# Kernel optimization log

Hardware: AMD Instinct MI355X
Metric: run time of the kernel (lower is better)

Reference implementation:

```python
import math
import jax, jax.numpy as jnp
from jax import lax

D_MODEL = 1024
BATCH = 1
SEQ = 16384
DEPTH = 4
DEC_BATCH = 16
DEC_SEQ = 64
PAST_LEN = 4096

CHUNK = 64
Q_BLOCK = 128
MIX_WIDTH = D_MODEL
GLA_WIDTH = MIX_WIDTH // 2
GLA_HEADS = 4
GLA_DV = GLA_WIDTH // GLA_HEADS
GLA_DK = GLA_DV // 2
GLA_GATE_RANK = 16
GLA_GATE_NORMALIZER = 16.0
DIFF_WIDTH = MIX_WIDTH - GLA_WIDTH
DIFF_HEADS = 4
DIFF_DV = DIFF_WIDTH // DIFF_HEADS
DIFF_HEAD_DIM = DIFF_DV // 2
DIFF_KDIM = 2 * DIFF_HEAD_DIM
T5_BUCKETS = 32
T5_MAX_DIST = 128
D_FF = ((8 * D_MODEL // 3 + 255) // 256) * 256
NEG_INF = -1e30
RMS_EPS = 1e-6
IN_SPLITS = (GLA_HEADS * GLA_DK, GLA_HEADS * GLA_DK, GLA_WIDTH, GLA_WIDTH, GLA_GATE_RANK,
             DIFF_HEADS * DIFF_KDIM, DIFF_HEADS * DIFF_KDIM, DIFF_WIDTH)
D_IN = 2 * GLA_HEADS * GLA_DK + 2 * GLA_WIDTH + GLA_GATE_RANK + 2 * DIFF_HEADS * DIFF_KDIM + DIFF_WIDTH


def split_points():
    pts, acc = [], 0
    for s in IN_SPLITS[:-1]:
        acc += s
        pts.append(acc)
    return pts


def rmsnorm(x, g):
    xf = x.astype(jnp.float32)
    y = xf * lax.rsqrt(jnp.mean(xf * xf, axis=-1, keepdims=True) + RMS_EPS)
    return (y * g.astype(jnp.float32)).astype(x.dtype)


def t5_bucket(rel):
    nb = T5_BUCKETS // 2
    max_exact = nb // 2
    ret = jnp.where(rel > 0, nb, 0)
    n = jnp.abs(rel)
    nf = jnp.maximum(n, 1).astype(jnp.float32)
    large = max_exact + (jnp.log(nf / max_exact) / math.log(T5_MAX_DIST / max_exact)
                         * (nb - max_exact)).astype(jnp.int32)
    large = jnp.minimum(large, nb - 1)
    return ret + jnp.where(n < max_exact, n, large)


def gla_chunk(S, q, k, v, log_a):
    L = q.shape[1]
    b = jnp.cumsum(log_a.astype(jnp.float32), axis=1)
    causal = jnp.tril(jnp.ones((L, L), dtype=bool))
    rel = b[:, :, None] - b[:, None, :]
    decay = jnp.exp(jnp.where(causal[None, :, :, None, None], rel, NEG_INF))
    scores = jnp.einsum('bthd,bshd,btshd->bhts', q, k, decay)
    o_intra = jnp.einsum('bhts,bshv->bthv', scores, v)
    o_inter = jnp.einsum('bthd,bhdv->bthv', q * jnp.exp(b), S)
    b_last = b[:, -1]
    k_dec = k * jnp.exp(b_last[:, None] - b)
    S_new = jnp.exp(b_last)[..., None] * S + jnp.einsum('bshd,bshv->bhdv', k_dec, v)
    return S_new.astype(S.dtype), (o_intra + o_inter).astype(jnp.float32)


def gla_prompt(q, k, v, log_a):
    B, T = q.shape[:2]
    n = T // CHUNK

    def to_chunks(a):
        return jnp.moveaxis(a.reshape(B, n, CHUNK, *a.shape[2:]), 1, 0)

    S0 = jnp.zeros((B, GLA_HEADS, GLA_DK, GLA_DV), jnp.float32)
    S_fin, o = lax.scan(lambda S, c: gla_chunk(S, *c), S0,
                        (to_chunks(q), to_chunks(k), to_chunks(v), to_chunks(log_a)))
    o = jnp.moveaxis(o, 0, 1).reshape(B, T, GLA_HEADS, GLA_DV)
    return o, S_fin


def diff_attend(q, k, v, qpos, kpos, lam, rel_bias):
    logits = jnp.einsum('bqhmd,bkhmd->bhmqk', q, k).astype(jnp.float32) * (DIFF_HEAD_DIM ** -0.5)
    bias = jnp.transpose(rel_bias[t5_bucket(kpos[None, :] - qpos[:, None])].astype(jnp.float32), (2, 0, 1))
    allowed = (kpos[None, :] // CHUNK) <= (qpos[:, None] // CHUNK)
    logits = jnp.where(allowed, logits + bias[None, :, None], NEG_INF)
    p = jax.nn.softmax(logits, axis=-1)
    a = p[:, :, 0] - lam * p[:, :, 1]
    return jnp.einsum('bhqk,bkhv->bqhv', a, v.astype(jnp.float32))


def diff_prompt(q, k, v, lam, rel_bias):
    B, T = q.shape[:2]
    nb = T // Q_BLOCK
    qb = jnp.moveaxis(q.reshape(B, nb, Q_BLOCK, *q.shape[2:]), 1, 0)
    starts = jnp.arange(nb, dtype=jnp.int32) * Q_BLOCK
    kpos = jnp.arange(T, dtype=jnp.int32)

    def block(args):
        qblk, s = args
        return diff_attend(qblk, k, v, s + jnp.arange(Q_BLOCK, dtype=jnp.int32), kpos, lam, rel_bias)

    o = lax.map(block, (qb, starts))
    return jnp.moveaxis(o, 0, 1).reshape(B, T, DIFF_HEADS, DIFF_DV)


def run_trunk(x, past_k, past_v, gla_state, w_in, gla_w_alpha2, gla_b_alpha, gla_norm_g,
              diff_lambda, diff_norm_g, w_out, norm_mix_g, norm_ffn_g, w_ffn_in, w_ffn_out,
              final_norm_g, rel_bias):
    B, T, _ = x.shape
    new_k, new_v, new_s = [], [], []
    for l in range(DEPTH):
        xn = rmsnorm(x, norm_mix_g[l])
        gq, gk, gv, gg, glr, dq, dk, dv = jnp.split(xn @ w_in[l], split_points(), axis=-1)
        q = gq.reshape(B, T, GLA_HEADS, GLA_DK) * (GLA_DK ** -0.5)
        k = gk.reshape(B, T, GLA_HEADS, GLA_DK)
        v = gv.reshape(B, T, GLA_HEADS, GLA_DV)
        z = (glr @ gla_w_alpha2[l] + gla_b_alpha[l]).astype(jnp.float32)
        log_a = (jax.nn.log_sigmoid(z) / GLA_GATE_NORMALIZER).reshape(B, T, GLA_HEADS, GLA_DK)
        if gla_state is None:
            o_gla, s_fin = gla_prompt(q, k, v, log_a)
        else:
            s_fin, o_gla = gla_chunk(gla_state[l], q, k, v, log_a)
        o_gla = rmsnorm(o_gla, gla_norm_g[l]).reshape(B, T, GLA_WIDTH) * jax.nn.silu(gg.astype(jnp.float32))
        lam_init = 0.8 - 0.6 * math.exp(-0.3 * l)
        lp = diff_lambda[l].astype(jnp.float32)
        lam = jnp.exp(jnp.sum(lp[0] * lp[1])) - jnp.exp(jnp.sum(lp[2] * lp[3])) + lam_init
        qd = dq.reshape(B, T, DIFF_HEADS, 2, DIFF_HEAD_DIM)
        kd = dk.reshape(B, T, DIFF_HEADS, 2, DIFF_HEAD_DIM)
        vd = dv.reshape(B, T, DIFF_HEADS, DIFF_DV)
        if past_k is None:
            o_diff = diff_prompt(qd, kd, vd, lam, rel_bias)
        else:
            P = past_k.shape[2]
            k_all = jnp.concatenate([past_k[l].reshape(B, P, DIFF_HEADS, 2, DIFF_HEAD_DIM), kd], axis=1)
            v_all = jnp.concatenate([past_v[l], vd], axis=1)
            qpos = P + jnp.arange(T, dtype=jnp.int32)
            kpos = jnp.arange(P + T, dtype=jnp.int32)
            o_diff = diff_attend(qd, k_all, v_all, qpos, kpos, lam, rel_bias)
        o_diff = rmsnorm(o_diff, diff_norm_g[l]).reshape(B, T, DIFF_WIDTH) * (1.0 - lam_init)
        x = x + jnp.concatenate([o_gla, o_diff], axis=-1).astype(x.dtype) @ w_out[l]
        hn = rmsnorm(x, norm_ffn_g[l])
        gate, up = jnp.split(hn @ w_ffn_in[l], 2, axis=-1)
        x = x + (jax.nn.silu(gate) * up) @ w_ffn_out[l]
        new_k.append(dk.reshape(B, T, DIFF_HEADS, DIFF_KDIM))
        new_v.append(vd)
        new_s.append(s_fin)
    y = rmsnorm(x, final_norm_g)
    return y, jnp.stack(new_k), jnp.stack(new_v), jnp.stack(new_s)


def setup_inputs(seed: int = 0) -> dict:
    key = jax.random.key(seed)
    ks = jax.random.split(key, 18)
    f32 = jnp.float32

    def nrm(k, shape, scale):
        return jax.random.normal(k, shape, f32) * scale

    return {
        'x_prompt': nrm(ks[0], (BATCH, SEQ, D_MODEL), 1.0),
        'x_sample': nrm(ks[1], (DEC_BATCH, DEC_SEQ, D_MODEL), 1.0),
        'cache_diff_k': nrm(ks[2], (DEPTH, DEC_BATCH, PAST_LEN, DIFF_HEADS, DIFF_KDIM), 1.0),
        'cache_diff_v': nrm(ks[3], (DEPTH, DEC_BATCH, PAST_LEN, DIFF_HEADS, DIFF_DV), 1.0),
        'state_gla': nrm(ks[4], (DEPTH, DEC_BATCH, GLA_HEADS, GLA_DK, GLA_DV), 0.5),
        'w_in': nrm(ks[5], (DEPTH, D_MODEL, D_IN), D_MODEL ** -0.5),
        'gla_w_alpha2': nrm(ks[6], (DEPTH, GLA_GATE_RANK, GLA_HEADS * GLA_DK), GLA_GATE_RANK ** -0.5),
        'gla_b_alpha': nrm(ks[7], (DEPTH, GLA_HEADS * GLA_DK), 0.1),
        'gla_norm_g': 1.0 + nrm(ks[8], (DEPTH, GLA_DV), 0.02),
        'diff_lambda': nrm(ks[9], (DEPTH, 4, DIFF_HEAD_DIM), 0.1),
        'diff_norm_g': 1.0 + nrm(ks[10], (DEPTH, DIFF_DV), 0.02),
        'w_out': nrm(ks[11], (DEPTH, MIX_WIDTH, D_MODEL), MIX_WIDTH ** -0.5),
        'norm_mix_g': 1.0 + nrm(ks[12], (DEPTH, D_MODEL), 0.02),
        'norm_ffn_g': 1.0 + nrm(ks[13], (DEPTH, D_MODEL), 0.02),
        'w_ffn_in': nrm(ks[14], (DEPTH, D_MODEL, 2 * D_FF), D_MODEL ** -0.5),
        'w_ffn_out': nrm(ks[15], (DEPTH, D_FF, D_MODEL), D_FF ** -0.5),
        'final_norm_g': 1.0 + nrm(ks[16], (D_MODEL,), 0.02),
        'rel_bias': nrm(ks[17], (T5_BUCKETS, DIFF_HEADS), 0.5),
    }


def reference(x_prompt, x_sample, cache_diff_k, cache_diff_v, state_gla, w_in, gla_w_alpha2,
              gla_b_alpha, gla_norm_g, diff_lambda, diff_norm_g, w_out, norm_mix_g, norm_ffn_g,
              w_ffn_in, w_ffn_out, final_norm_g, rel_bias):
    y_prompt, new_k_prompt, new_v_prompt, new_gla_prompt = run_trunk(
        x_prompt, None, None, None, w_in, gla_w_alpha2, gla_b_alpha, gla_norm_g, diff_lambda,
        diff_norm_g, w_out, norm_mix_g, norm_ffn_g, w_ffn_in, w_ffn_out, final_norm_g, rel_bias)
    y_sample, new_k_sample, new_v_sample, new_gla_sample = run_trunk(
        x_sample, cache_diff_k, cache_diff_v, state_gla, w_in, gla_w_alpha2, gla_b_alpha, gla_norm_g,
        diff_lambda, diff_norm_g, w_out, norm_mix_g, norm_ffn_g, w_ffn_in, w_ffn_out, final_norm_g, rel_bias)
    return (y_prompt, y_sample, new_k_prompt, new_v_prompt, new_gla_prompt,
            new_k_sample, new_v_sample, new_gla_sample)
```

## Files before the change

### kernel.hip

```cpp
#include <hip/hip_runtime.h>
#include <cstdio>
#include <cstdint>
namespace pg8 {
#define PG8_LAS __attribute__((address_space(3)))
typedef unsigned short bf16_t;
typedef short bf16x8 __attribute__((ext_vector_type(8)));
typedef float f32x4 __attribute__((ext_vector_type(4)));
typedef unsigned u32x4 __attribute__((ext_vector_type(4)));
constexpr int BM = 256, BK = 64, HALF = 128, HTB = HALF * BK * 2  , STAGE_BYTES = 8 * HTB, NXCD = 8, WGM = 8;

__host__ __device__ __forceinline__ int lds_byte(int r, int c) { const int st = (r >> 4) * 2 + (c >> 5), rr = r & 15, cc = c & 31, ob = rr * 64 + cc * 2; return st * 1024 + (ob ^ (((ob >> 9) & 1) << 5)); }
__host__ __device__ __forceinline__ void stage_rc(int b, int& R, int& C) { const int st = b / 1024, sb = b % 1024, swz = sb ^ (((sb >> 9) & 1) << 5); R = (st >> 1) * 16 + swz / 64; C = (st & 1) * 32 + (swz % 64) / 2; }
__host__ __device__ __forceinline__ int perm32(int rho) { const int n = rho >> 4, i = rho & 15; return 8 * (i >> 2) + 4 * n + (i & 3); }

struct Unit { int pm, pn; };
struct Gemm { const bf16_t* A; const bf16_t* Bt; int M, N, K; };

struct StaticOrder {
    int nM, nN, nwg, G, c;
    __host__ __device__ void init(int M, int N, int G_, int c_) { nM = M / BM; nN = N / BM; nwg = nM * nN; G = G_; c = c_; }
    __host__ __device__ bool next(int i, Unit& u) const {
        const long L = (long)i * G + c; if (L >= nwg) return false;
        int wgid = (int)L; { const int q = nwg / NXCD, r = nwg % NXCD, xcd = wgid % NXCD, off = wgid / NXCD; wgid = (xcd < r ? xcd * (q + 1) : r * (q + 1) + (xcd - r) * q) + off; }
        const int nig = WGM * nN, gid = wgid / nig, fm = gid * WGM, gsz = (nM - fm) < WGM ? (nM - fm) : WGM;
// ... 16 lines not shown
constexpr int PROMPT_ROWS = 16384;

struct EpiIn {
    static constexpr bool PERM = true, AFTER_DRAIN = false;
    unsigned char* ws; float* out; int layer;
    size_t act_off, loga_off;
    const PG8_LAS float* rstd;
    __device__ __forceinline__ void operator()(const f32x4 (&acc)[2][2][4][2], const Unit& u, int wr, int wc, int fr, int fq, int ui) const {
        const int row0 = u.pm * BM + wr * 64 + fr; const int pn = u.pn; const int cl0 = wc * 32 + 8 * fq;
        float* fo = nullptr; int fld = 512;
        if (pn == 2) { fo = (float*)(ws + loga_off) + (size_t)row0 * 256 + cl0; fld = 256; }
        else if (pn >= 9) { const bool samp = (u.pm >= PROMPT_ROWS / BM); const bool isv = (pn >= 11);
            const size_t b = samp ? (isv ? (size_t)87162880 : (size_t)85065728) + (size_t)layer * 524288 : (isv ? (size_t)51380224 : (size_t)17825792) + (size_t)layer * 8388608;
            fo = out + b + (size_t)(row0 - (samp ? PROMPT_ROWS : 0)) * 512 + ((pn - 9) & 1) * 256 + cl0; }
        bf16_t* ab = (bf16_t*)(ws + act_off) + (size_t)row0 * IN_N + pn * BM + cl0;
#pragma unroll
        for (int ai = 0; ai < 2; ++ai)
#pragma unroll
            for (int m = 0; m < 4; ++m) { const size_t ro = (size_t)(ai * HALF + m * 16);
                const float rs = rstd[ui * BM + wr * 64 + fr + ai * HALF + m * 16];
#pragma unroll
                for (int bj = 0; bj < 2; ++bj) { f32x4 v0 = acc[ai][bj][m][0] * rs, v1 = acc[ai][bj][m][1] * rs;
                    u32x4 w; w.x = cvt_pk_bf16(v0[0], v0[1]); w.y = cvt_pk_bf16(v0[2], v0[3]); w.z = cvt_pk_bf16(v1[0], v1[1]); w.w = cvt_pk_bf16(v1[2], v1[3]);
                    *(u32x4*)(ab + ro * IN_N + bj * HALF) = w;
                    if (fo) { *(f32x4*)(fo + ro * fld + bj * HALF) = v0; *(f32x4*)(fo + ro * fld + bj * HALF + 4) = v1; } } }
    }
};

struct EpiSwi {
    static constexpr bool PERM = true, AFTER_DRAIN = false;
    bf16_t* H; int ldh; const PG8_LAS float* rstd;
    __device__ __forceinline__ void operator()(const f32x4 (&acc)[2][2][4][2], const Unit& u, int wr, int wc, int fr, int fq, int ui) const {
        const int row0 = u.pm * BM + wr * 64 + fr; bf16_t* hb = H + (size_t)row0 * ldh + u.pn * HALF + wc * 32 + 8 * fq;
#pragma unroll
        for (int ai = 0; ai < 2; ++ai)
// ... 283 lines not shown
};
__device__ __forceinline__ int grid_n() { return (int)gridDim.x; }
__device__ __forceinline__ int vcu_id() { const int G = (int)gridDim.x, bx = (int)blockIdx.x; return (G % 8 == 0) ? (bx % 8) * (G / 8) + bx / 8 : bx; }
__device__ __forceinline__ int fresh_tid() { int t = threadIdx.x; asm volatile("" : "+v"(t)); return t; }

__device__ __forceinline__ void tr_store(LAS float* scr, bf16* WT, int K, int dstrow0, int k0, int lane) {
    LDS_WAIT(); asm volatile("" ::: "memory");
    const int c = lane & 7;
#pragma unroll
    for (int j = 0; j < 4; ++j) { const int n = (lane >> 3) + 8 * j; const LAS float* s = scr + (8 * c) * 33 + n;
        v4u o; o.x = pk2(s[0 * 33], s[1 * 33]); o.y = pk2(s[2 * 33], s[3 * 33]); o.z = pk2(s[4 * 33], s[5 * 33]); o.w = pk2(s[6 * 33], s[7 * 33]);
        *(GAS v4u*)(WT + (size_t)(dstrow0 + n) * K + k0 + 8 * c) = o; }
    LDS_WAIT(); asm volatile("" ::: "memory");
}
__device__ __forceinline__ void tr_item(const float* W, int ld, int K, int srccol0, bf16* WT, int dstrow0, int k0, LAS float* scr, int lane, const float* gk) {
#pragma unroll 16
    for (int i = 0; i < 32; ++i) { const int kk = 2 * i + (lane >> 5); float v = W[(size_t)(k0 + kk) * ld + srccol0 + (lane & 31)]; if (gk) v *= gk[k0 + kk]; scr[kk * 33 + (lane & 31)] = v; }
    tr_store(scr, WT, K, dstrow0, k0, lane);
}
__device__ __forceinline__ void tr_item_z(const float* Win, const float* a2, int n0z, bf16* WT, int k0, LAS float* scr, int lane, const float* gk) {
    float av[16];
#pragma unroll
    for (int r = 0; r < 16; ++r) av[r] = a2[r * 256 + n0z + (lane & 31)];
#pragma unroll 8
    for (int i = 0; i < 32; ++i) { const int kk = 2 * i + (lane >> 5); const float* wr_ = Win + (size_t)(k0 + kk) * WIN_ORIG + 1536; float s = 0.f;
#pragma unroll
        for (int r = 0; r < 16; ++r) s = fmaf(wr_[r], av[r], s);
        scr[kk * 33 + (lane & 31)] = s * gk[k0 + kk]; }
    tr_store(scr, WT, DM, 512 + n0z, k0, lane);
}

struct Args { const float* in[18]; float* out; unsigned char* ws; };
constexpr int PTAB_OFF = MISC_OFF + 128;
__device__ __forceinline__ const float* inp(const Frame& F, int i) {
    const volatile LAS unsigned* t = (const volatile LAS unsigned*)(F.lds + PTAB_OFF) + 2 * i;
    const unsigned lo = __builtin_amdgcn_readfirstlane(t[0]), hi = __builtin_amdgcn_readfirstlane(t[1]);
    return (const float*)(((unsigned long long)hi << 32) | lo);
}
__device__ __forceinline__ float* outp(const Frame& F) { return (float*)inp(F, 18); }
__device__ __forceinline__ unsigned char* wsp(const Frame& F) { return (unsigned char*)inp(F, 19); }

__device__ __forceinline__ void p0_prologue(Frame& F) {
    const int tid_ = fresh_tid(), lane_ = tid_ & 63, wave_ = __builtin_amdgcn_readfirstlane(tid_ >> 6);
    LAS float* scr = (LAS float*)(F.lds + RING_OFF + wave_ * 16384);
    const int gw = vcu_id() * NWAVES + wave_, NGW = grid_n() * NWAVES;
    constexpr int I_IN = 16 * 104, I_OUT = 16 * 32, I_F1 = 16 * 176, I_F2 = 44 * 32, I_L = I_IN + I_OUT + I_F1 + I_F2;
    for (int it = gw; it < DEPTH * I_L; it += NGW) {
        const int l = it / I_L; int r = it % I_L;
        unsigned char* wl = wsp(F) + WS_W + (size_t)l * W_LAYER;
        if (r < I_IN) { const int kb = r / 104, nb = r % 104, n0 = 32 * nb; const float* W = inp(F, 5) + (size_t)l * DM * WIN_ORIG;
// ... 43 lines not shown
        for (int j = 0; j < 4; ++j) o[64 * j] = v[j] * rstd * gv[j];
    }
}

constexpr int RSTD_OFF = MISC_OFF + 512;
static_assert(RSTD_OFF + 8 * 256 * 4 <= LDS_BYTES, "rstd table");
__device__ __forceinline__ void rstd_prepass(Frame& F, const pg8::StaticOrder& S, const float* rsq) {
    const int tid_ = fresh_tid(); LAS float* tab = (LAS float*)(F.lds + RSTD_OFF);
    for (int idx = tid_; idx < 8 * 256; idx += NWAVES * 64) { pg8::Unit u; if (!S.next(idx >> 8, u)) break; tab[idx] = pg8::row_rstd(rsq, u.pm * 256 + (idx & 255)); }
    __syncthreads();
}

namespace att {
typedef float f32x8 __attribute__((ext_vector_type(8)));
typedef unsigned u32x4 __attribute__((ext_vector_type(4)));
constexpr float SCALE = 0.125f, THR = 8.f;
constexpr int SHM_V = 16384, SHM_K = 16384;
constexpr int OFF_V = 0, OFF_K = 2 * SHM_V;
constexpr int RK = 0, RV = 3 * SHM_K;
constexpr int OFF_WS = 6 * SHM_K, OFF_TAB = OFF_WS + 2048, TAB_N = 384, OFF_LAM = OFF_TAB + 4 * TAB_N * 4, OFF_G3 = OFF_LAM + 256, OFF_END = OFF_G3 + 1024;
static_assert(OFF_END <= RING_BYTES, "attention LDS map");
#define KSWZ(row, colB) ((row) * 256 + ((colB) ^ (((row) & 7) << 4)))
#define SBAR() __builtin_amdgcn_sched_barrier(0)
__device__ __forceinline__ int crow(int r, int hi) { return (r & 3) + 8 * (r >> 2) + 4 * hi; }
__device__ __forceinline__ unsigned cvtpk(float lo, float hi) { unsigned r; asm volatile("v_cvt_pk_bf16_f32 %0, %1, %2" : "=v"(r) : "v"(lo), "v"(hi)); return r; }
template <bool F32> struct Stage;
template <> struct Stage<false> { using E = bf16; using T = bf16x8;
  __device__ static __forceinline__ T ld8(const E* p) { return *reinterpret_cast<const bf16x8*>(p); }
  __device__ static __forceinline__ bf16x8 tobf(T x) { return x; } };
template <> struct Stage<true> { using E = float; using T = f32x8;
  __device__ static __forceinline__ T ld8(const E* p) { return *reinterpret_cast<const f32x8*>(p); }
  __device__ static __forceinline__ bf16x8 tobf(T x) { u32x4 w = {cvtpk(x[0], x[1]), cvtpk(x[2], x[3]), cvtpk(x[4], x[5]), cvtpk(x[6], x[7])}; return __builtin_bit_cast(bf16x8, w); } };

__device__ __forceinline__ void partialSM(f32x16& p0, f32x16& p1, float& m_reg, float& mn, float& alpha) {
  constexpr float C = SCALE * 1.4426950408889634f;
  float pmax = p0[0];
#pragma unroll
  for (int r = 1; r < 16; ++r) pmax = fmaxf(pmax, p0[r]);
#pragma unroll
  for (int r = 0; r < 16; ++r) pmax = fmaxf(pmax, p1[r]);
  { auto rr = __builtin_amdgcn_permlane32_swap(__float_as_uint(pmax), __float_as_uint(pmax), false, false);
    pmax = fmaxf(__uint_as_float(rr[0]), __uint_as_float(rr[1])); }
  if (__builtin_expect(__all(pmax - m_reg <= THR / SCALE), 1)) { mn = m_reg; alpha = 1.f; }
  else { mn = fmaxf(m_reg, pmax); alpha = __builtin_amdgcn_exp2f((m_reg - mn) * C); m_reg = mn; }
  float mnC = -mn * C;
#pragma unroll
  for (int r = 0; r < 16; ++r) p0[r] = fmaf(p0[r], C, mnC);
#pragma unroll
  for (int r = 0; r < 16; ++r) p1[r] = fmaf(p1[r], C, mnC);
#pragma unroll
  for (int r = 0; r < 16; ++r) p0[r] = __builtin_amdgcn_exp2f(p0[r]);
}
__device__ __forceinline__ void finishSM(f32x16& p0, f32x16& p1, float alpha, float& l_reg, bf16x8& pa0, bf16x8& pa1, bf16x8& pa2, bf16x8& pa3) {
#pragma unroll
  for (int r = 0; r < 16; ++r) p1[r] = __builtin_amdgcn_exp2f(p1[r]);
  float ps = 0;
#pragma unroll
  for (int r = 0; r < 16; ++r) ps += p0[r];
#pragma unroll
  for (int r = 0; r < 16; ++r) ps += p1[r];
  { auto rr = __builtin_amdgcn_permlane32_swap(__float_as_uint(ps), __float_as_uint(ps), false, false);
    ps = __uint_as_float(rr[0]) + __uint_as_float(rr[1]); }
  l_reg = l_reg * alpha + ps;
#define PK4(P, BASE, OUT) do { unsigned a0 = cvtpk(P[BASE + 0], P[BASE + 1]), a1 = cvtpk(P[BASE + 2], P[BASE + 3]);   \
// ... 33 lines not shown
}
__device__ __forceinline__ void pv_d0(f32x16* o, const LAS char* vb, bf16x8 pa0, bf16x8 pa1, bf16x8 pa2, bf16x8 pa3) {
  pv_one<0>(o[0], vb, pa0, pa1, pa2, pa3); pv_one<1>(o[1], vb, pa0, pa1, pa2, pa3); pv_one<2>(o[2], vb, pa0, pa1, pa2, pa3); pv_one<3>(o[3], vb, pa0, pa1, pa2, pa3);
}

__device__ __forceinline__ int t5_bucket(int rel) {
  const int ret = rel > 0 ? 16 : 0; const int n = rel < 0 ? -rel : rel;
  if (n < 8) return ret + n;
  int large = 8 + (31 - __builtin_clz((unsigned)(n * n))) - 6; if (large > 15) large = 15;
  return ret + large;
}
__device__ __forceinline__ void attn_setup(LAS unsigned char* lds, const float* rel_bias, const float* lamp  , int layer) {
  const int tid = fresh_tid();
  LAS float* tab = (LAS float*)(lds + OFF_TAB);
  for (int e = tid; e < 4 * TAB_N; e += 512) { const int h = e / TAB_N, idx = e % TAB_N, rel = idx - 255;
    tab[e] = (rel_bias[t5_bucket(rel) * 4 + h] - rel_bias[15 * 4 + h]) * (1.f / SCALE); }
  if (tid < 64) { const float a = lamp[tid] * lamp[64 + tid], b = lamp[128 + tid] * lamp[192 + tid];
    const float sa = wave_sum(a), sb = wave_sum(b);
    if (tid == 0) { const float lam_init = 0.8f - 0.6f * expf(-0.3f * (float)layer);
      ((LAS float*)(lds + OFF_LAM))[0] = expf(sa) - expf(sb) + lam_init; ((LAS float*)(lds + OFF_LAM))[1] = 1.f - lam_init; } }
  __syncthreads();
}


__device__ __forceinline__ void glds16(const void* gsrc, unsigned lds_dst) { unsigned keep;
  asm volatile("s_mov_b32 %0, m0\n\ts_mov_b32 m0, %2\n\ts_nop 0\n\tglobal_load_lds_dwordx4 %1, off\n\ts_mov_b32 m0, %0" : "=&s"(keep) : "v"(gsrc), "s"(lds_dst) : "memory"); }
__device__ __forceinline__ void attn_unit_prompt(LAS unsigned char* lds, const bf16* Kg, const bf16* Vg, const bf16* Qrow0, bf16* Orow0, int NT, int qpos0, int h, const float* gnorm) {
  constexpr int LDK = 3328;
  const int tid = fresh_tid(), wid = __builtin_amdgcn_readfirstlane(tid >> 6), lane = tid & 63, r32 = lane & 31, hi = lane >> 5;
  const int g = wid >> 2, rb = wid & 3;
  LAS char* K_lds = (LAS char*)lds + RK; LAS char* V_lds = (LAS char*)lds + RV;
  LAS float* wsf = (LAS float*)(lds + OFF_WS) + wid * 64; LAS float* li_l = wsf; LAS float* al_l = wsf + 32;
  const LAS float* tab = (const LAS float*)(lds + OFF_TAB) + h * TAB_N;
  float m_reg = -1e30f, l_reg = 0; f32x16 o[4] = {}; bf16x8 qr[4];
  const bf16* Qw = Qrow0 + (size_t)(rb * 32 + r32) * 3328 + g * 64 + hi * 8;
#pragma unroll
  for (int d0 = 0; d0 < 4; ++d0) qr[d0] = *reinterpret_cast<const bf16x8*>(Qw + d0 * 16);
  const int qpos = qpos0 + rb * 32 + r32;
  unsigned kso[2], vso[2];
#pragma unroll
  for (int p = 0; p < 2; ++p) { const int row = 8 * wid + 4 * p + (lane >> 4); kso[p] = (unsigned)(row * LDK * 2 + (((lane & 15) ^ (row & 7)) << 4));
    const int kk = wid * 8 + ((lane & 31) >> 2), k = (kk & ~0xC) | ((kk & 4) << 1) | ((kk & 8) >> 1), c = (2 * p + (lane >> 5)) * 32 + (lane & 3) * 8; vso[p] = (unsigned)((k * LDK + c) * 2); }
  const int pw = wid * 2048; const unsigned kl0 = (unsigned)(uintptr_t)K_lds, vl0 = (unsigned)(uintptr_t)V_lds;
#define DMA_K(t, so) do { const char* kb_ = (const char*)(Kg + (size_t)(t) * 64 * LDK); _Pragma("unroll") for (int p_ = 0; p_ < 2; ++p_) \
    glds16(kb_ + kso[p_], (unsigned)__builtin_amdgcn_readfirstlane((int)(kl0 + (unsigned)((so) + pw + p_ * 1024)))); } while (0)
#define DMA_V(t, so) do { const char* vb_ = (const char*)(Vg + (size_t)(t) * 64 * LDK); _Pragma("unroll") for (int p_ = 0; p_ < 2; ++p_) \
    glds16(vb_ + vso[p_], (unsigned)__builtin_amdgcn_readfirstlane((int)(vl0 + (unsigned)((so) + pw + p_ * 1024)))); } while (0)
#define WAITBAR(j) do { if ((j) + 2 < NT) asm volatile("s_waitcnt vmcnt(4)\n\ts_barrier" ::: "memory"); else asm volatile("s_waitcnt vmcnt(0)\n\ts_barrier" ::: "memory"); } while (0)
#define RESC(a) do { if (__any((a) < 1.f)) { if (hi == 0) al_l[r32] = (a); asm volatile("s_waitcnt lgkmcnt(0)" ::: "memory"); \
    _Pragma("unroll") for (int d = 0; d < 4; ++d) _Pragma("unroll") for (int r = 0; r < 16; ++r) o[d][r] *= al_l[crow(r, hi)]; } } while (0)
#define BIASMASK(P0, P1, j) do { if ((j) >= NT - 4) { const bool msk_ = ((j) == NT - 1 && rb < 2); \
    if (msk_) { _Pragma("unroll") for (int r = 0; r < 16; ++r) { P0[r] = -1e30f; P1[r] = -1e30f; } } \
    else { const int base_ = 64 * (j) - qpos + 255 + 4 * hi; \
      _Pragma("unroll") for (int r = 0; r < 16; ++r) { const int i0_ = base_ + (r & 3) + 8 * (r >> 2); P0[r] += tab[i0_]; P1[r] += tab[i0_ + 32]; } } } } while (0)
#define ROT() do { const int t_ = s0; s0 = s1; s1 = s2; s2 = t_; } while (0)
  const LAS char* vrd = V_lds + v_rd_base(lane);
  f32x16 pA0, pA1, pB0, pB1; float mnA, mnB, alA = 1.f, alB = 1.f; bf16x8 pa0, pa1, pa2, pa3;
  int s0 = 2 * SHM_K, s1 = 0, s2 = SHM_K;
  asm volatile("s_waitcnt vmcnt(0)" ::: "memory");
  DMA_K(0, 0); DMA_K(1, SHM_K); DMA_V(0, 0);
  WAITBAR(0); DMA_K(2, s0); DMA_V(1, s2);
  qkt<false>(pA0, pA1, K_lds + s1, qr, nullptr, r32, hi, g); BIASMASK(pA0, pA1, 0); partialSM(pA0, pA1, m_reg, mnA, alA);
  ROT();
  for (int j = 1; j + 1 < NT; j += 2) {
    WAITBAR(j); if (j + 2 < NT) DMA_K(j + 2, s0); DMA_V(j + 1, s2);
    qkt<false>(pB0, pB1, K_lds + s1, qr, nullptr, r32, hi, g); finishSM(pA0, pA1, alA, l_reg, pa0, pa1, pa2, pa3);
    pv_d0(o, vrd + s0, pa0, pa1, pa2, pa3); BIASMASK(pB0, pB1, j); partialSM(pB0, pB1, m_reg, mnB, alB); RESC(alB);
    ROT();
    WAITBAR(j + 1); if (j + 3 < NT) DMA_K(j + 3, s0); if (j + 2 < NT) DMA_V(j + 2, s2);
    qkt<false>(pA0, pA1, K_lds + s1, qr, nullptr, r32, hi, g); finishSM(pB0, pB1, alB, l_reg, pa0, pa1, pa2, pa3);
    pv_d0(o, vrd + s0, pa0, pa1, pa2, pa3); BIASMASK(pA0, pA1, j + 1); partialSM(pA0, pA1, m_reg, mnA, alA); RESC(alA);
    ROT();
  }
  WAITBAR(NT - 1);
  qkt<false>(pB0, pB1, K_lds + s1, qr, nullptr, r32, hi, g); finishSM(pA0, pA1, alA, l_reg, pa0, pa1, pa2, pa3);
  pv_d0(o, vrd + s0, pa0, pa1, pa2, pa3); BIASMASK(pB0, pB1, NT - 1); partialSM(pB0, pB1, m_reg, mnB, alB); RESC(alB);
  finishSM(pB0, pB1, alB, l_reg, pa0, pa1, pa2, pa3);
  pv_d0(o, vrd + s1, pa0, pa1, pa2, pa3);
#undef DMA_K
#undef DMA_V
#undef WAITBAR
#undef RESC
#undef BIASMASK
#undef ROT
  if (hi == 0) li_l[r32] = l_reg;
  asm volatile("s_waitcnt lgkmcnt(0)" ::: "memory");
  float rli[16];
#pragma unroll
  for (int r = 0; r < 16; ++r) rli[r] = __builtin_amdgcn_rcpf(li_l[crow(r, hi)]);
  __syncthreads();
  LAS float* X = (LAS float*)lds + rb * 4096 + lane;
  if (g == 1) {
#pragma unroll
    for (int r = 0; r < 16; ++r)
#pragma unroll
      for (int d0 = 0; d0 < 4; ++d0) X[(r * 4 + d0) * 64] = o[d0][r] * rli[r];
  }
  __syncthreads();
  if (g == 0) {
// ... 15 lines not shown
    for (int r = 0; r < 16; ++r) { const int orow = crow(r, hi);
#pragma unroll
      for (int d0 = 0; d0 < 4; ++d0) Ow[(size_t)orow * 1024 + d0 * 32] = (bf16)f2bf(o[d0][r] * ss[r] * gn[d0]); }
  }
  __syncthreads();
}

__device__ __forceinline__ void attn_unit_sample(LAS unsigned char* lds, const float* Kg, const float* Vg, const float* Kl, const float* Vl, const bf16* Qrow0, bf16* Orow0,
                                                 int qpos0, int h, const float* gnorm) {
  using St = Stage<true>; constexpr int LDK = 512, NT = 65;
  const int tid = fresh_tid(), wid = __builtin_amdgcn_readfirstlane(tid >> 6), lane = tid & 63, r32 = lane & 31, hi = lane >> 5;
  const int g = wid & 1, rb = (wid >> 1) & 1; const bool live = wid < 4;
  LAS char* V_lds = (LAS char*)lds + OFF_V; LAS char* K_lds = (LAS char*)lds + OFF_K;
  LAS float* wsf = (LAS float*)(lds + OFF_WS) + wid * 64; LAS float* li_l = wsf; LAS float* al_l = wsf + 32;
  const LAS float* tab = (const LAS float*)(lds + OFF_TAB) + h * TAB_N;
  float m_reg = -1e30f, l_reg = 0; f32x16 o[4] = {}; bf16x8 qr[4];
  const bf16* Qw = Qrow0 + (size_t)(rb * 32 + r32) * 3328 + g * 64 + hi * 8;
#pragma unroll
  for (int d0 = 0; d0 < 4; ++d0) qr[d0] = *reinterpret_cast<const bf16x8*>(Qw + d0 * 16);
  const int qpos = qpos0 + rb * 32 + r32;
  const int sr = tid >> 4, sc = (tid & 15) * 8, vst0 = v_st(sr, sc), vst1 = v_st(32 + sr, sc);
  const LAS char* vb0 = V_lds + v_rd_base(lane);
  typename St::T vs0, vs1, ks0, ks1;
#define SLOAD1(t) do { const float* kb_ = (t) < 64 ? Kg + (size_t)(t) * 64 * LDK : Kl; const float* vb_ = (t) < 64 ? Vg + (size_t)(t) * 64 * LDK : Vl; \
    vs0 = St::ld8(vb_ + (size_t)sr * LDK + sc); vs1 = St::ld8(vb_ + (size_t)(32 + sr) * LDK + sc); ks0 = St::ld8(kb_ + (size_t)sr * LDK + sc); ks1 = St::ld8(kb_ + (size_t)(32 + sr) * LDK + sc); } while (0)
#define SWRITE1(b) do { *(LAS bf16x8*)(V_lds + (b) * SHM_V + vst0) = St::tobf(vs0); *(LAS bf16x8*)(V_lds + (b) * SHM_V + vst1) = St::tobf(vs1); const int kc = sc * 2; \
    *(LAS bf16x8*)(K_lds + (b) * SHM_K + KSWZ(sr, kc)) = St::tobf(ks0); *(LAS bf16x8*)(K_lds + (b) * SHM_K + KSWZ(32 + sr, kc)) = St::tobf(ks1); } while (0)
  SLOAD1(0); asm volatile("s_waitcnt vmcnt(0)" ::: "memory"); SWRITE1(0); __syncthreads();
  for (int j = 0; j < NT; ++j) {
    const int bsel = j & 1;
    if (j + 1 < NT) SLOAD1(j + 1);
    SBAR();
    if (live) { f32x16 p0, p1; float mn, al; bf16x8 pa0, pa1, pa2, pa3;
      qkt<false>(p0, p1, K_lds + bsel * SHM_K, qr, nullptr, r32, hi, g);
      if (j >= NT - 3) { const int base_ = 64 * j - qpos + 255 + 4 * hi;
#pragma unroll
        for (int r = 0; r < 16; ++r) { const int i0_ = base_ + (r & 3) + 8 * (r >> 2); p0[r] += tab[i0_]; p1[r] += tab[i0_ + 32]; } }
      partialSM(p0, p1, m_reg, mn, al);
      if (__any(al < 1.f)) { if (hi == 0) al_l[r32] = al; asm volatile("s_waitcnt lgkmcnt(0)" ::: "memory");
#pragma unroll
        for (int d = 0; d < 4; ++d)
#pragma unroll
          for (int r = 0; r < 16; ++r) o[d][r] *= al_l[crow(r, hi)]; }
      finishSM(p0, p1, al, l_reg, pa0, pa1, pa2, pa3); SBAR();
      pv_d0(o, vb0 + bsel * SHM_V, pa0, pa1, pa2, pa3); }
    SBAR();
    if (j + 1 < NT) { asm volatile("s_waitcnt vmcnt(0)" ::: "memory"); SWRITE1(bsel ^ 1); }
    __syncthreads();
  }
#undef SLOAD1
#undef SWRITE1
  if (hi == 0) li_l[r32] = l_reg;
  asm volatile("s_waitcnt lgkmcnt(0)" ::: "memory");
  float rli[16];
#pragma unroll
  for (int r = 0; r < 16; ++r) rli[r] = __builtin_amdgcn_rcpf(li_l[crow(r, hi)]);
  LAS float* X = (LAS float*)lds + rb * 4096 + lane;
  if (live && g == 1) {
#pragma unroll
    for (int r = 0; r < 16; ++r)
#pragma unroll
      for (int d0 = 0; d0 < 4; ++d0) X[(r * 4 + d0) * 64] = o[d0][r] * rli[r];
  }
  __syncthreads();
  if (live && g == 0) {
    const float lam = ((const LAS float*)(lds + OFF_LAM))[0], osc = ((const LAS float*)(lds + OFF_LAM))[1];
// ... 385 lines not shown
```

Baseline: 5.202 ms.

## Fold softmax scale into Q, warp-specialize decode attention loads, vectorize weight transpose

The input-projection epilogue now pre-scales the diff-attention Q columns by scale*log2e, so the prompt attention softmax drops its per-element FMA. The running max is folded into the QK^T MFMA accumulator init (negm), and the bias table is rescaled to match. The decode attention kernel becomes warp-specialized: non-compute waves stream K/V from global into double-buffered LDS while compute waves run the flash loop with lighter barriers. Separately, the weight transpose loads use f32x4 vector reads and the pointer-table address is made opaque. Risks include numerical drift from the bf16 pre-scaled Q and barrier/count correctness in the new producer-consumer loop.

```diff
diff --git a/kernel.hip b/kernel.hip
--- a/kernel.hip
+++ b/kernel.hip
@@ -54,11 +54,12 @@
             const size_t b = samp ? (isv ? (size_t)87162880 : (size_t)85065728) + (size_t)layer * 524288 : (isv ? (size_t)51380224 : (size_t)17825792) + (size_t)layer * 8388608;
             fo = out + b + (size_t)(row0 - (samp ? PROMPT_ROWS : 0)) * 512 + ((pn - 9) & 1) * 256 + cl0; }
         bf16_t* ab = (bf16_t*)(ws + act_off) + (size_t)row0 * IN_N + pn * BM + cl0;
+        const float qsc = (pn == 7 || pn == 8) ? 0.18033688011112042f : 1.f;
 #pragma unroll
         for (int ai = 0; ai < 2; ++ai)
 #pragma unroll
             for (int m = 0; m < 4; ++m) { const size_t ro = (size_t)(ai * HALF + m * 16);
-                const float rs = rstd[ui * BM + wr * 64 + fr + ai * HALF + m * 16];
+                const float rs = rstd[ui * BM + wr * 64 + fr + ai * HALF + m * 16] * qsc;
 #pragma unroll
                 for (int bj = 0; bj < 2; ++bj) { f32x4 v0 = acc[ai][bj][m][0] * rs, v1 = acc[ai][bj][m][1] * rs;
                     u32x4 w; w.x = cvt_pk_bf16(v0[0], v0[1]); w.y = cvt_pk_bf16(v0[2], v0[3]); w.z = cvt_pk_bf16(v1[0], v1[1]); w.w = cvt_pk_bf16(v1[2], v1[3]);
@@ -372,8 +373,12 @@
     LDS_WAIT(); asm volatile("" ::: "memory");
 }
 __device__ __forceinline__ void tr_item(const float* W, int ld, int K, int srccol0, bf16* WT, int dstrow0, int k0, LAS float* scr, int lane, const float* gk) {
-#pragma unroll 16
-    for (int i = 0; i < 32; ++i) { const int kk = 2 * i + (lane >> 5); float v = W[(size_t)(k0 + kk) * ld + srccol0 + (lane & 31)]; if (gk) v *= gk[k0 + kk]; scr[kk * 33 + (lane & 31)] = v; }
+    const int ks = lane >> 3, nq = (lane & 7) * 4; f32x4 v[8];
+#pragma unroll
+    for (int i = 0; i < 8; ++i) v[i] = *(const f32x4*)(W + (size_t)(k0 + 8 * i + ks) * ld + srccol0 + nq);
+#pragma unroll
+    for (int i = 0; i < 8; ++i) { const int kk = 8 * i + ks; f32x4 x = v[i]; if (gk) x = x * gk[k0 + kk];
+        LAS float* d = scr + kk * 33 + nq; d[0] = x[0]; d[1] = x[1]; d[2] = x[2]; d[3] = x[3]; }
     tr_store(scr, WT, K, dstrow0, k0, lane);
 }
 __device__ __forceinline__ void tr_item_z(const float* Win, const float* a2, int n0z, bf16* WT, int k0, LAS float* scr, int lane, const float* gk) {
@@ -391,7 +396,8 @@
 struct Args { const float* in[18]; float* out; unsigned char* ws; };
 constexpr int PTAB_OFF = MISC_OFF + 128;
 __device__ __forceinline__ const float* inp(const Frame& F, int i) {
-    const volatile LAS unsigned* t = (const volatile LAS unsigned*)(F.lds + PTAB_OFF) + 2 * i;
+    unsigned off = (unsigned)(PTAB_OFF + 8 * i); asm volatile("" : "+v"(off));
+    const volatile LAS unsigned* t = (const volatile LAS unsigned*)(F.lds + off);
     const unsigned lo = __builtin_amdgcn_readfirstlane(t[0]), hi = __builtin_amdgcn_readfirstlane(t[1]);
     return (const float*)(((unsigned long long)hi << 32) | lo);
 }
@@ -465,11 +471,11 @@
 namespace att {
 typedef float f32x8 __attribute__((ext_vector_type(8)));
 typedef unsigned u32x4 __attribute__((ext_vector_type(4)));
-constexpr float SCALE = 0.125f, THR = 8.f;
+constexpr float THRL = 8.f * 1.4426950408889634f;
 constexpr int SHM_V = 16384, SHM_K = 16384;
 constexpr int OFF_V = 0, OFF_K = 2 * SHM_V;
 constexpr int RK = 0, RV = 3 * SHM_K;
-constexpr int OFF_WS = 6 * SHM_K, OFF_TAB = OFF_WS + 2048, TAB_N = 384, OFF_LAM = OFF_TAB + 4 * TAB_N * 4, OFF_G3 = OFF_LAM + 256, OFF_END = OFF_G3 + 1024;
+constexpr int OFF_WS = 6 * SHM_K, OFF_TAB = OFF_WS + 2048, TAB_N = 384, OFF_LAM = OFF_TAB + 4 * TAB_N * 4, OFF_G3 = OFF_LAM + 256, OFF_QL = OFF_G3 + 1024, OFF_END = OFF_QL + 4 * 4096;
 static_assert(OFF_END <= RING_BYTES, "attention LDS map");
 #define KSWZ(row, colB) ((row) * 256 + ((colB) ^ (((row) & 7) << 4)))
 #define SBAR() __builtin_amdgcn_sched_barrier(0)
@@ -483,22 +489,23 @@
   __device__ static __forceinline__ T ld8(const E* p) { return *reinterpret_cast<const f32x8*>(p); }
   __device__ static __forceinline__ bf16x8 tobf(T x) { u32x4 w = {cvtpk(x[0], x[1]), cvtpk(x[2], x[3]), cvtpk(x[4], x[5]), cvtpk(x[6], x[7])}; return __builtin_bit_cast(bf16x8, w); } };
 
+__device__ __forceinline__ float rowmax32(const f32x16& p0, const f32x16& p1) {
+  float pmax = p0[0];
+#pragma unroll
+  for (int r = 1; r < 16; ++r) pmax = fmaxf(pmax, p0[r]);
+#pragma unroll
+  for (int r = 0; r < 16; ++r) pmax = fmaxf(pmax, p1[r]);
+  auto rr = __builtin_amdgcn_permlane32_swap(__float_as_uint(pmax), __float_as_uint(pmax), false, false);
+  return fmaxf(__uint_as_float(rr[0]), __uint_as_float(rr[1]));
+}
 __device__ __forceinline__ void partialSM(f32x16& p0, f32x16& p1, float& m_reg, float& mn, float& alpha) {
-  constexpr float C = SCALE * 1.4426950408889634f;
-  float pmax = p0[0];
-#pragma unroll
-  for (int r = 1; r < 16; ++r) pmax = fmaxf(pmax, p0[r]);
-#pragma unroll
-  for (int r = 0; r < 16; ++r) pmax = fmaxf(pmax, p1[r]);
-  { auto rr = __builtin_amdgcn_permlane32_swap(__float_as_uint(pmax), __float_as_uint(pmax), false, false);
-    pmax = fmaxf(__uint_as_float(rr[0]), __uint_as_float(rr[1])); }
-  if (__builtin_expect(__all(pmax - m_reg <= THR / SCALE), 1)) { mn = m_reg; alpha = 1.f; }
-  else { mn = fmaxf(m_reg, pmax); alpha = __builtin_amdgcn_exp2f((m_reg - mn) * C); m_reg = mn; }
-  float mnC = -mn * C;
-#pragma unroll
-  for (int r = 0; r < 16; ++r) p0[r] = fmaf(p0[r], C, mnC);
-#pragma unroll
-  for (int r = 0; r < 16; ++r) p1[r] = fmaf(p1[r], C, mnC);
+  const float pmax = rowmax32(p0, p1);
+  if (__builtin_expect(__all(pmax - m_reg <= THRL), 1)) { mn = m_reg; alpha = 1.f; }
+  else { mn = fmaxf(m_reg, pmax); alpha = __builtin_amdgcn_exp2f(m_reg - mn); m_reg = mn; }
+#pragma unroll
+  for (int r = 0; r < 16; ++r) p0[r] -= mn;
+#pragma unroll
+  for (int r = 0; r < 16; ++r) p1[r] -= mn;
 #pragma unroll
   for (int r = 0; r < 16; ++r) p0[r] = __builtin_amdgcn_exp2f(p0[r]);
 }
@@ -562,7 +569,7 @@
   const int tid = fresh_tid();
   LAS float* tab = (LAS float*)(lds + OFF_TAB);
   for (int e = tid; e < 4 * TAB_N; e += 512) { const int h = e / TAB_N, idx = e % TAB_N, rel = idx - 255;
-    tab[e] = (rel_bias[t5_bucket(rel) * 4 + h] - rel_bias[15 * 4 + h]) * (1.f / SCALE); }
+    tab[e] = (rel_bias[t5_bucket(rel) * 4 + h] - rel_bias[15 * 4 + h]) * 1.4426950408889634f; }
   if (tid < 64) { const float a = lamp[tid] * lamp[64 + tid], b = lamp[128 + tid] * lamp[192 + tid];
     const float sa = wave_sum(a), sb = wave_sum(b);
     if (tid == 0) { const float lam_init = 0.8f - 0.6f * expf(-0.3f * (float)layer);
@@ -580,57 +587,85 @@
   LAS char* K_lds = (LAS char*)lds + RK; LAS char* V_lds = (LAS char*)lds + RV;
   LAS float* wsf = (LAS float*)(lds + OFF_WS) + wid * 64; LAS float* li_l = wsf; LAS float* al_l = wsf + 32;
   const LAS float* tab = (const LAS float*)(lds + OFF_TAB) + h * TAB_N;
-  float m_reg = -1e30f, l_reg = 0; f32x16 o[4] = {}; bf16x8 qr[4];
+  float mhat = 0.f, l_reg = 0.f; f32x16 o[4] = {}; bf16x8 qr[4];
+  f32x16 negm = {};
   const bf16* Qw = Qrow0 + (size_t)(rb * 32 + r32) * 3328 + g * 64 + hi * 8;
 #pragma unroll
   for (int d0 = 0; d0 < 4; ++d0) qr[d0] = *reinterpret_cast<const bf16x8*>(Qw + d0 * 16);
   const int qpos = qpos0 + rb * 32 + r32;
-  unsigned kso[2], vso[2];
-#pragma unroll
-  for (int p = 0; p < 2; ++p) { const int row = 8 * wid + 4 * p + (lane >> 4); kso[p] = (unsigned)(row * LDK * 2 + (((lane & 15) ^ (row & 7)) << 4));
-    const int kk = wid * 8 + ((lane & 31) >> 2), k = (kk & ~0xC) | ((kk & 4) << 1) | ((kk & 8) >> 1), c = (2 * p + (lane >> 5)) * 32 + (lane & 3) * 8; vso[p] = (unsigned)((k * LDK + c) * 2); }
+  unsigned kso0, vso0;
+  { const int row = 8 * wid + (lane >> 4); kso0 = (unsigned)(row * LDK * 2 + (((lane & 15) ^ (row & 7)) << 4));
+    const int kk = wid * 8 + ((lane & 31) >> 2), k = (kk & ~0xC) | ((kk & 4) << 1) | ((kk & 8) >> 1), c = (lane >> 5) * 32 + (lane & 3) * 8; vso0 = (unsigned)((k * LDK + c) * 2); }
+#define KSO(p_) ((p_) == 0 ? kso0 : kso0 + (unsigned)(4 * LDK * 2) + ((kso0 & 64u) ? (unsigned)-64 : 64u))
+#define VSO(p_) (vso0 + (unsigned)((p_) * 128))
   const int pw = wid * 2048; const unsigned kl0 = (unsigned)(uintptr_t)K_lds, vl0 = (unsigned)(uintptr_t)V_lds;
 #define DMA_K(t, so) do { const char* kb_ = (const char*)(Kg + (size_t)(t) * 64 * LDK); _Pragma("unroll") for (int p_ = 0; p_ < 2; ++p_) \
-    glds16(kb_ + kso[p_], (unsigned)__builtin_amdgcn_readfirstlane((int)(kl0 + (unsigned)((so) + pw + p_ * 1024)))); } while (0)
+    glds16(kb_ + KSO(p_), (unsigned)__builtin_amdgcn_readfirstlane((int)(kl0 + (unsigned)((so) + pw + p_ * 1024)))); } while (0)
 #define DMA_V(t, so) do { const char* vb_ = (const char*)(Vg + (size_t)(t) * 64 * LDK); _Pragma("unroll") for (int p_ = 0; p_ < 2; ++p_) \
-    glds16(vb_ + vso[p_], (unsigned)__builtin_amdgcn_readfirstlane((int)(vl0 + (unsigned)((so) + pw + p_ * 1024)))); } while (0)
+    glds16(vb_ + VSO(p_), (unsigned)__builtin_amdgcn_readfirstlane((int)(vl0 + (unsigned)((so) + pw + p_ * 1024)))); } while (0)
 #define WAITBAR(j) do { if ((j) + 2 < NT) asm volatile("s_waitcnt vmcnt(4)\n\ts_barrier" ::: "memory"); else asm volatile("s_waitcnt vmcnt(0)\n\ts_barrier" ::: "memory"); } while (0)
 #define RESC(a) do { if (__any((a) < 1.f)) { if (hi == 0) al_l[r32] = (a); asm volatile("s_waitcnt lgkmcnt(0)" ::: "memory"); \
     _Pragma("unroll") for (int d = 0; d < 4; ++d) _Pragma("unroll") for (int r = 0; r < 16; ++r) o[d][r] *= al_l[crow(r, hi)]; } } while (0)
+#define QKT(P0, P1, Ks) do { const LAS char* ks_ = (Ks); _Pragma("unroll") for (int d0 = 0; d0 < 4; ++d0) { const int cb = ((g * 4 + d0) * 16 + hi * 8) * 2; \
+      const bf16x8 b0 = *(const LAS bf16x8*)(ks_ + KSWZ(r32, cb)); const bf16x8 b1 = *(const LAS bf16x8*)(ks_ + KSWZ(32 + r32, cb)); \
+      if (d0 == 0) { P0 = __builtin_amdgcn_mfma_f32_32x32x16_bf16(b0, qr[0], negm, 0, 0, 0); P1 = __builtin_amdgcn_mfma_f32_32x32x16_bf16(b1, qr[0], negm, 0, 0, 0); } \
+      else { P0 = __builtin_amdgcn_mfma_f32_32x32x16_bf16(b0, qr[d0], P0, 0, 0, 0); P1 = __builtin_amdgcn_mfma_f32_32x32x16_bf16(b1, qr[d0], P1, 0, 0, 0); } } } while (0)
+#define PARTIAL(P0, P1, AL, FIRST) do { const float rm_ = rowmax32(P0, P1); AL = 1.f; \
+    if ((FIRST) || __any(rm_ > THRL)) { const float dl_ = (FIRST) ? rm_ : fmaxf(rm_, 0.f); mhat += dl_; \
+      _Pragma("unroll") for (int r = 0; r < 16; ++r) { P0[r] -= dl_; P1[r] -= dl_; } \
+      _Pragma("unroll") for (int r = 0; r < 16; ++r) negm[r] = -mhat; \
+      if (!(FIRST)) { AL = __builtin_amdgcn_exp2f(-dl_); l_reg *= AL; } } \
+    _Pragma("unroll") for (int r = 0; r < 16; ++r) P0[r] = __builtin_amdgcn_exp2f(P0[r]); } while (0)
+#define FINISH(P0, P1) do { _Pragma("unroll") for (int r = 0; r < 16; ++r) P1[r] = __builtin_amdgcn_exp2f(P1[r]); \
+    { float ps_ = 0.f; _Pragma("unroll") for (int r = 0; r < 16; ++r) ps_ += P0[r]; _Pragma("unroll") for (int r = 0; r < 16; ++r) ps_ += P1[r]; \
+      auto rr_ = __builtin_amdgcn_permlane32_swap(__float_as_uint(ps_), __float_as_uint(ps_), false, false); l_reg += __uint_as_float(rr_[0]) + __uint_as_float(rr_[1]); } \
+    PK4_(P0, 0, pa0); PK4_(P0, 8, pa1); PK4_(P1, 0, pa2); PK4_(P1, 8, pa3); } while (0)
+#define PK4_(P, BASE, OUT) do { unsigned a0 = cvtpk(P[BASE + 0], P[BASE + 1]), a1 = cvtpk(P[BASE + 2], P[BASE + 3]);   \
+    unsigned b0 = cvtpk(P[BASE + 4], P[BASE + 5]), b1 = cvtpk(P[BASE + 6], P[BASE + 7]);                              \
+    auto r0 = __builtin_amdgcn_permlane32_swap(a0, b0, false, false); auto r1 = __builtin_amdgcn_permlane32_swap(a1, b1, false, false); \
+    u32x4 w = {r0[0], r1[0], r0[1], r1[1]}; OUT = __builtin_bit_cast(bf16x8, w); } while (0)
+#define PV(vp) do { const LAS char* vp_ = (vp); pv_d0(o, vp_, pa0, pa1, pa2, pa3); } while (0)
 #define BIASMASK(P0, P1, j) do { if ((j) >= NT - 4) { const bool msk_ = ((j) == NT - 1 && rb < 2); \
     if (msk_) { _Pragma("unroll") for (int r = 0; r < 16; ++r) { P0[r] = -1e30f; P1[r] = -1e30f; } } \
     else { const int base_ = 64 * (j) - qpos + 255 + 4 * hi; \
       _Pragma("unroll") for (int r = 0; r < 16; ++r) { const int i0_ = base_ + (r & 3) + 8 * (r >> 2); P0[r] += tab[i0_]; P1[r] += tab[i0_ + 32]; } } } } while (0)
 #define ROT() do { const int t_ = s0; s0 = s1; s1 = s2; s2 = t_; } while (0)
   const LAS char* vrd = V_lds + v_rd_base(lane);
-  f32x16 pA0, pA1, pB0, pB1; float mnA, mnB, alA = 1.f, alB = 1.f; bf16x8 pa0, pa1, pa2, pa3;
+  f32x16 pA0, pA1, pB0, pB1; float alA = 1.f, alB = 1.f; bf16x8 pa0, pa1, pa2, pa3;
   int s0 = 2 * SHM_K, s1 = 0, s2 = SHM_K;
   asm volatile("s_waitcnt vmcnt(0)" ::: "memory");
   DMA_K(0, 0); DMA_K(1, SHM_K); DMA_V(0, 0);
   WAITBAR(0); DMA_K(2, s0); DMA_V(1, s2);
-  qkt<false>(pA0, pA1, K_lds + s1, qr, nullptr, r32, hi, g); BIASMASK(pA0, pA1, 0); partialSM(pA0, pA1, m_reg, mnA, alA);
+  QKT(pA0, pA1, K_lds + s1); BIASMASK(pA0, pA1, 0); PARTIAL(pA0, pA1, alA, true);
   ROT();
   for (int j = 1; j + 1 < NT; j += 2) {
     WAITBAR(j); if (j + 2 < NT) DMA_K(j + 2, s0); DMA_V(j + 1, s2);
-    qkt<false>(pB0, pB1, K_lds + s1, qr, nullptr, r32, hi, g); finishSM(pA0, pA1, alA, l_reg, pa0, pa1, pa2, pa3);
-    pv_d0(o, vrd + s0, pa0, pa1, pa2, pa3); BIASMASK(pB0, pB1, j); partialSM(pB0, pB1, m_reg, mnB, alB); RESC(alB);
+    QKT(pB0, pB1, K_lds + s1); FINISH(pA0, pA1);
+    PV(vrd + s0); BIASMASK(pB0, pB1, j); PARTIAL(pB0, pB1, alB, false); RESC(alB);
     ROT();
     WAITBAR(j + 1); if (j + 3 < NT) DMA_K(j + 3, s0); if (j + 2 < NT) DMA_V(j + 2, s2);
-    qkt<false>(pA0, pA1, K_lds + s1, qr, nullptr, r32, hi, g); finishSM(pB0, pB1, alB, l_reg, pa0, pa1, pa2, pa3);
-    pv_d0(o, vrd + s0, pa0, pa1, pa2, pa3); BIASMASK(pA0, pA1, j + 1); partialSM(pA0, pA1, m_reg, mnA, alA); RESC(alA);
+    QKT(pA0, pA1, K_lds + s1); FINISH(pB0, pB1);
+    PV(vrd + s0); BIASMASK(pA0, pA1, j + 1); PARTIAL(pA0, pA1, alA, false); RESC(alA);
     ROT();
   }
   WAITBAR(NT - 1);
-  qkt<false>(pB0, pB1, K_lds + s1, qr, nullptr, r32, hi, g); finishSM(pA0, pA1, alA, l_reg, pa0, pa1, pa2, pa3);
-  pv_d0(o, vrd + s0, pa0, pa1, pa2, pa3); BIASMASK(pB0, pB1, NT - 1); partialSM(pB0, pB1, m_reg, mnB, alB); RESC(alB);
-  finishSM(pB0, pB1, alB, l_reg, pa0, pa1, pa2, pa3);
-  pv_d0(o, vrd + s1, pa0, pa1, pa2, pa3);
+  QKT(pB0, pB1, K_lds + s1); FINISH(pA0, pA1);
+  PV(vrd + s0); BIASMASK(pB0, pB1, NT - 1); PARTIAL(pB0, pB1, alB, false); RESC(alB);
+  FINISH(pB0, pB1);
+  PV(vrd + s1);
 #undef DMA_K
 #undef DMA_V
+#undef KSO
+#undef VSO
 #undef WAITBAR
 #undef RESC
 #undef BIASMASK
 #undef ROT
+#undef QKT
+#undef PARTIAL
+#undef FINISH
+#undef PK4_
+#undef PV
   if (hi == 0) li_l[r32] = l_reg;
   asm volatile("s_waitcnt lgkmcnt(0)" ::: "memory");
   float rli[16];
@@ -676,24 +711,38 @@
   LAS char* V_lds = (LAS char*)lds + OFF_V; LAS char* K_lds = (LAS char*)lds + OFF_K;
   LAS float* wsf = (LAS float*)(lds + OFF_WS) + wid * 64; LAS float* li_l = wsf; LAS float* al_l = wsf + 32;
   const LAS float* tab = (const LAS float*)(lds + OFF_TAB) + h * TAB_N;
-  float m_reg = -1e30f, l_reg = 0; f32x16 o[4] = {}; bf16x8 qr[4];
-  const bf16* Qw = Qrow0 + (size_t)(rb * 32 + r32) * 3328 + g * 64 + hi * 8;
-#pragma unroll
-  for (int d0 = 0; d0 < 4; ++d0) qr[d0] = *reinterpret_cast<const bf16x8*>(Qw + d0 * 16);
-  const int qpos = qpos0 + rb * 32 + r32;
-  const int sr = tid >> 4, sc = (tid & 15) * 8, vst0 = v_st(sr, sc), vst1 = v_st(32 + sr, sc);
-  const LAS char* vb0 = V_lds + v_rd_base(lane);
-  typename St::T vs0, vs1, ks0, ks1;
-#define SLOAD1(t) do { const float* kb_ = (t) < 64 ? Kg + (size_t)(t) * 64 * LDK : Kl; const float* vb_ = (t) < 64 ? Vg + (size_t)(t) * 64 * LDK : Vl; \
-    vs0 = St::ld8(vb_ + (size_t)sr * LDK + sc); vs1 = St::ld8(vb_ + (size_t)(32 + sr) * LDK + sc); ks0 = St::ld8(kb_ + (size_t)sr * LDK + sc); ks1 = St::ld8(kb_ + (size_t)(32 + sr) * LDK + sc); } while (0)
-#define SWRITE1(b) do { *(LAS bf16x8*)(V_lds + (b) * SHM_V + vst0) = St::tobf(vs0); *(LAS bf16x8*)(V_lds + (b) * SHM_V + vst1) = St::tobf(vs1); const int kc = sc * 2; \
-    *(LAS bf16x8*)(K_lds + (b) * SHM_K + KSWZ(sr, kc)) = St::tobf(ks0); *(LAS bf16x8*)(K_lds + (b) * SHM_K + KSWZ(32 + sr, kc)) = St::tobf(ks1); } while (0)
-  SLOAD1(0); asm volatile("s_waitcnt vmcnt(0)" ::: "memory"); SWRITE1(0); __syncthreads();
-  for (int j = 0; j < NT; ++j) {
-    const int bsel = j & 1;
-    if (j + 1 < NT) SLOAD1(j + 1);
-    SBAR();
-    if (live) { f32x16 p0, p1; float mn, al; bf16x8 pa0, pa1, pa2, pa3;
+  float l_reg = 0; f32x16 o[4] = {};
+#define BARRIER1() asm volatile("s_waitcnt lgkmcnt(0)\n\ts_barrier" ::: "memory")
+  if (!live) {
+    const int lt = tid - 256, sr = lt >> 4, sc = (lt & 15) * 8;
+    typename St::T A[8], B[8];
+#define LLOAD(X, t) do { const float* kb_ = (t) < 64 ? Kg + (size_t)(t) * 64 * LDK : Kl; const float* vb_ = (t) < 64 ? Vg + (size_t)(t) * 64 * LDK : Vl; \
+      _Pragma("unroll") for (int i_ = 0; i_ < 4; ++i_) { X[i_] = St::ld8(vb_ + (size_t)(sr + 16 * i_) * LDK + sc); X[4 + i_] = St::ld8(kb_ + (size_t)(sr + 16 * i_) * LDK + sc); } } while (0)
+#define LWRITE(X, b) do { _Pragma("unroll") for (int i_ = 0; i_ < 4; ++i_) { *(LAS bf16x8*)(V_lds + (b) * SHM_V + v_st(sr + 16 * i_, sc)) = St::tobf(X[i_]); \
+      *(LAS bf16x8*)(K_lds + (b) * SHM_K + KSWZ(sr + 16 * i_, sc * 2)) = St::tobf(X[4 + i_]); } } while (0)
+    LLOAD(A, 0); LLOAD(B, 1);
+    asm volatile("s_waitcnt vmcnt(16)" ::: "memory"); LWRITE(A, 0); BARRIER1();
+    for (int t = 0; t < NT; t += 2) {
+      if (t + 2 < NT) LLOAD(A, t + 2);
+      if (t + 1 < NT) { if (t + 2 < NT) asm volatile("s_waitcnt vmcnt(16)" ::: "memory"); else asm volatile("s_waitcnt vmcnt(0)" ::: "memory"); LWRITE(B, 1); }
+      BARRIER1();
+      if (t + 1 >= NT) break;
+      if (t + 3 < NT) LLOAD(B, t + 3);
+      if (t + 2 < NT) { if (t + 3 < NT) asm volatile("s_waitcnt vmcnt(16)" ::: "memory"); else asm volatile("s_waitcnt vmcnt(0)" ::: "memory"); LWRITE(A, 0); }
+      BARRIER1();
+    }
+#undef LLOAD
+#undef LWRITE
+  } else {
+    float m_reg = -1e30f; bf16x8 qr[4];
+    const bf16* Qw = Qrow0 + (size_t)(rb * 32 + r32) * 3328 + g * 64 + hi * 8;
+#pragma unroll
+    for (int d0 = 0; d0 < 4; ++d0) qr[d0] = *reinterpret_cast<const bf16x8*>(Qw + d0 * 16);
+    const int qpos = qpos0 + rb * 32 + r32;
+    const LAS char* vb0 = V_lds + v_rd_base(lane);
+    BARRIER1();
+    for (int j = 0; j < NT; ++j) { const int bsel = j & 1;
+      f32x16 p0, p1; float mn, al; bf16x8 pa0, pa1, pa2, pa3;
       qkt<false>(p0, p1, K_lds + bsel * SHM_K, qr, nullptr, r32, hi, g);
       if (j >= NT - 3) { const int base_ = 64 * j - qpos + 255 + 4 * hi;
 #pragma unroll
@@ -704,14 +753,12 @@
         for (int d = 0; d < 4; ++d)
 #pragma unroll
           for (int r = 0; r < 16; ++r) o[d][r] *= al_l[crow(r, hi)]; }
-      finishSM(p0, p1, al, l_reg, pa0, pa1, pa2, pa3); SBAR();
-      pv_d0(o, vb0 + bsel * SHM_V, pa0, pa1, pa2, pa3); }
-    SBAR();
-    if (j + 1 < NT) { asm volatile("s_waitcnt vmcnt(0)" ::: "memory"); SWRITE1(bsel ^ 1); }
-    __syncthreads();
+      finishSM(p0, p1, al, l_reg, pa0, pa1, pa2, pa3);
+      pv_d0(o, vb0 + bsel * SHM_V, pa0, pa1, pa2, pa3);
+      BARRIER1(); }
   }
-#undef SLOAD1
-#undef SWRITE1
+#undef BARRIER1
+  __syncthreads();
   if (hi == 0) li_l[r32] = l_reg;
   asm volatile("s_waitcnt lgkmcnt(0)" ::: "memory");
   float rli[16];
```

Result: faster. 5.019 ms (-3.5%).
